# Optimization experiments

Measured on AMD Instinct MI355X. Metric: run time of the kernel, lower is better.

The kernel has to match this reference:

```python
import math
import jax
import jax.numpy as jnp
from jax import lax
import numpy as np

D_MODEL = 4096
BATCH = 2
SEQ = 8192
DEPTH = 2

EPS = 1e-6
SSD_W = 2048
SSD_HEAD_DIM = 64
SSD_HEADS = SSD_W // SSD_HEAD_DIM
SSD_GROUPS = 8
SSD_STATE = 128
SSD_CONV = 4
SSD_CHUNK = 128
SSD_CONV_DIM = SSD_W + 2 * SSD_GROUPS * SSD_STATE
SWA_W = 1024
SWA_HEAD_DIM = 64
SWA_HEADS = SWA_W // SWA_HEAD_DIM
SWA_KV_HEADS = 4
WINDOW = 128
REL_BUCKETS = 32
REL_MAX_DIST = 128
GLA_W = 1024
GLA_HEADS = 4
GLA_DV = GLA_W // GLA_HEADS
GLA_DK = GLA_DV // 2
GLA_K_TOT = GLA_HEADS * GLA_DK
GLA_RANK = 16
GLA_TAU = 16.0
GLA_CHUNK = 64
D_MIX = SSD_W + SWA_W + GLA_W
D_FF = 11008
FFN_CONV = 3
SPLIT_SIZES = (SSD_W, SSD_CONV_DIM, SSD_HEADS,
               SWA_W, SWA_KV_HEADS * SWA_HEAD_DIM, SWA_KV_HEADS * SWA_HEAD_DIM,
               GLA_K_TOT, GLA_K_TOT, GLA_W, GLA_W, GLA_RANK)
D_IN = sum(SPLIT_SIZES)


def rmsnorm(x, w):
    xf = x.astype(jnp.float32)
    y = xf * lax.rsqrt(jnp.mean(xf * xf, axis=-1, keepdims=True) + EPS)
    return (y * w.astype(jnp.float32)).astype(x.dtype)


def causal_dwconv(x, w, b):
    K = w.shape[0]
    S = x.shape[1]
    xp = jnp.pad(x, ((0, 0), (K - 1, 0), (0, 0)))
    y = b
    for i in range(K):
        y = y + xp[:, i:i + S] * w[i]
    return y


def t5_bucket(dist):
    max_exact = REL_BUCKETS // 2
    d = jnp.maximum(dist.astype(jnp.float32), 1.0)
    large = max_exact + (jnp.log(d / max_exact) / math.log(REL_MAX_DIST / max_exact)
                         * (REL_BUCKETS - max_exact)).astype(jnp.int32)
    large = jnp.minimum(large, REL_BUCKETS - 1)
    return jnp.where(dist < max_exact, dist, large)


def t5_window_bias(rel_bias):
    qi = jnp.arange(WINDOW)[:, None]
    kj = jnp.arange(2 * WINDOW)[None, :]
    dist = jnp.clip(qi + WINDOW - kj, 0, WINDOW - 1)
    b = rel_bias[t5_bucket(dist)]
    b = jnp.transpose(b, (2, 0, 1))
    return b.reshape(SWA_KV_HEADS, SWA_HEADS // SWA_KV_HEADS, WINDOW, 2 * WINDOW).astype(jnp.float32)


def ssd_chunked(x, dt, A, Bm, Cm):
    b, s, h, p = x.shape
    g, n = Bm.shape[2], Bm.shape[3]
    r = h // g
    L = SSD_CHUNK
    c = s // L
    xd = (x * dt[..., None]).reshape(b, c, L, g, r, p)
    a_cs = jnp.cumsum((dt * A).reshape(b, c, L, g, r), axis=2)
    Bc = Bm.reshape(b, c, L, g, n)
    Cc = Cm.reshape(b, c, L, g, n)
    tril = jnp.tril(jnp.ones((L, L), bool))
    seg = a_cs[:, :, :, None] - a_cs[:, :, None, :]
    decay = jnp.exp(jnp.where(tril[:, :, None, None], seg, -jnp.inf))
    cb = jnp.einsum('bclgn,bcsgn->bclsg', Cc, Bc)
    y_diag = jnp.einsum('bclsgr,bcsgrp->bclgrp', cb[..., None] * decay, xd)
    decay_to_end = jnp.exp(a_cs[:, :, -1:] - a_cs)
    states = jnp.einsum('bcsgn,bcsgrp->bcgrpn', Bc, xd * decay_to_end[..., None])
    chunk_decay = jnp.exp(a_cs[:, :, -1])

    def step(hs, inp):
        st, dec = inp
        return hs * dec[..., None, None] + st, hs

    h0 = jnp.zeros((b, g, r, p, n), jnp.float32)
    _, prev = lax.scan(step, h0, (jnp.moveaxis(states, 1, 0), jnp.moveaxis(chunk_decay, 1, 0)))
    prev = jnp.moveaxis(prev, 0, 1)
    y_off = jnp.einsum('bclgn,bcgrpn->bclgrp', Cc, prev) * jnp.exp(a_cs)[..., None]
    return (y_diag + y_off).reshape(b, s, h, p)


def ssd_mixer(z, xbc, dt_raw, conv_w, conv_b, dt_bias, a_log, d_skip, norm_w):
    Bsz, S, _ = z.shape
    f32 = jnp.float32
    xbc = jax.nn.silu(causal_dwconv(xbc, conv_w, conv_b))
    xs, Bm, Cm = jnp.split(xbc, [SSD_W, SSD_W + SSD_GROUPS * SSD_STATE], axis=-1)
    xs = xs.astype(f32).reshape(Bsz, S, SSD_HEADS, SSD_HEAD_DIM)
    Bm = Bm.astype(f32).reshape(Bsz, S, SSD_GROUPS, SSD_STATE)
    Cm = Cm.astype(f32).reshape(Bsz, S, SSD_GROUPS, SSD_STATE)
    dt = jax.nn.softplus(dt_raw.astype(f32) + dt_bias.astype(f32))
    A = -jnp.exp(a_log.astype(f32))
    y = ssd_chunked(xs, dt, A, Bm, Cm) + xs * d_skip.astype(f32)[:, None]
    y = y.reshape(Bsz, S, SSD_W) * jax.nn.silu(z.astype(f32))
    yg = y.reshape(Bsz, S, SSD_GROUPS, SSD_W // SSD_GROUPS)
    yg = yg * lax.rsqrt(jnp.mean(yg * yg, axis=-1, keepdims=True) + EPS)
    return (yg.reshape(Bsz, S, SSD_W) * norm_w.astype(f32)).astype(z.dtype)


def swa_mixer(q, k, v, sinks, bias, norm_w):
    Bsz, S, _ = q.shape
    W = WINDOW
    nb = S // W
    G = SWA_HEADS // SWA_KV_HEADS
    f32 = jnp.float32
    qb = q.reshape(Bsz, nb, W, SWA_KV_HEADS, G, SWA_HEAD_DIM)
    k = k.reshape(Bsz, S, SWA_KV_HEADS, SWA_HEAD_DIM)
    v = v.reshape(Bsz, S, SWA_KV_HEADS, SWA_HEAD_DIM)

    def band(t):
        prev = jnp.pad(t, ((0, 0), (W, 0), (0, 0), (0, 0)))[:, :S]
        shp = (Bsz, nb, W, SWA_KV_HEADS, SWA_HEAD_DIM)
        return jnp.concatenate([prev.reshape(shp), t.reshape(shp)], axis=2)

    kb, vb = band(k), band(v)
    s = jnp.einsum('bnqhgd,bnkhd->bnhgqk', qb, kb).astype(f32) * (SWA_HEAD_DIM ** -0.5) + bias
    qi = jnp.arange(W)[:, None]
    kj = jnp.arange(2 * W)[None, :]
    dist = qi + W - kj
    valid = (dist >= 0) & (dist < W)
    valid_blk = jnp.where((jnp.arange(nb) == 0)[:, None, None], valid & (kj >= W), valid)
    s = jnp.where(valid_blk[None, :, None, None], s, -jnp.inf)
    sk = sinks.astype(f32).reshape(SWA_KV_HEADS, G)[None, None, :, :, None, None]
    m = jnp.maximum(jnp.max(s, axis=-1, keepdims=True), sk)
    p = jnp.exp(s - m)
    p = p / (jnp.sum(p, axis=-1, keepdims=True) + jnp.exp(sk - m))
    o = jnp.einsum('bnhgqk,bnkhd->bnqhgd', p.astype(v.dtype), vb).reshape(Bsz, S, SWA_W)
    return rmsnorm(o, norm_w)


def gla_mixer(q, k, v, g_out, g_lr, w_gate, b_gate, norm_w):
    Bsz, S, _ = q.shape
    L = GLA_CHUNK
    c = S // L
    f32 = jnp.float32
    log_a = jax.nn.log_sigmoid(g_lr.astype(f32) @ w_gate.astype(f32) + b_gate.astype(f32)) / GLA_TAU
    shp_k = (Bsz, c, L, GLA_HEADS, GLA_DK)
    q = q.astype(f32).reshape(shp_k) * (GLA_DK ** -0.5)
    k = k.astype(f32).reshape(shp_k)
    v = v.astype(f32).reshape(Bsz, c, L, GLA_HEADS, GLA_DV)
    b_cum = jnp.cumsum(log_a.reshape(shp_k), axis=2)
    q_dec = q * jnp.exp(b_cum)
    k_inv = k * jnp.exp(-b_cum)
    causal = jnp.tril(jnp.ones((L, L), bool))
    att = jnp.where(causal, jnp.einsum('bclhk,bcshk->bchls', q_dec, k_inv), 0.0)
    o = jnp.einsum('bchls,bcshv->bclhv', att, v)
    k_end = k * jnp.exp(b_cum[:, :, -1:] - b_cum)
    states = jnp.einsum('bcshk,bcshv->bchkv', k_end, v)
    decay = jnp.exp(b_cum[:, :, -1])

    def step(st_c, inp):
        st, dec = inp
        return st_c * dec[..., None] + st, st_c

    s0 = jnp.zeros((Bsz, GLA_HEADS, GLA_DK, GLA_DV), f32)
    _, prev = lax.scan(step, s0, (jnp.moveaxis(states, 1, 0), jnp.moveaxis(decay, 1, 0)))
    prev = jnp.moveaxis(prev, 0, 1)
    o = o + jnp.einsum('bclhk,bchkv->bclhv', q_dec, prev)
    o = o.reshape(Bsz, S, GLA_HEADS, GLA_DV)
    o = o * lax.rsqrt(jnp.mean(o * o, axis=-1, keepdims=True) + EPS) * norm_w.astype(f32)
    o = o.reshape(Bsz, S, GLA_W) * jax.nn.silu(g_out.astype(f32))
    return o.astype(g_out.dtype)


def setup_inputs(seed: int = 0) -> dict:
    key = jax.random.key(seed)
    ks = jax.random.split(key, 24)
    f32 = jnp.float32
    Ld = DEPTH

    def nrm(k, shape, scale):
        return jax.random.normal(k, shape, f32) * scale

    def gain(k, shape):
        return 1.0 + 0.02 * jax.random.normal(k, shape, f32)

    dt0 = jnp.exp(jax.random.uniform(ks[5], (Ld, SSD_HEADS), f32, math.log(1e-3), math.log(1e-1)))
    dt_bias = dt0 + jnp.log(-jnp.expm1(-dt0))
    a_log = jnp.log(jax.random.uniform(ks[6], (Ld, SSD_HEADS), f32, 1.0, 16.0))
    return {
        "x": nrm(ks[0], (BATCH, SEQ, D_MODEL), 1.0),
        "attn_norm": gain(ks[1], (Ld, D_MODEL)),
        "w_in": nrm(ks[2], (Ld, D_MODEL, D_IN), D_MODEL ** -0.5),
        "ssd_conv_w": nrm(ks[3], (Ld, SSD_CONV, SSD_CONV_DIM), SSD_CONV ** -0.5),
        "ssd_conv_b": nrm(ks[4], (Ld, SSD_CONV_DIM), 0.02),
        "ssd_dt_bias": dt_bias,
        "ssd_a_log": a_log,
        "ssd_d": 1.0 + 0.1 * jax.random.normal(ks[7], (Ld, SSD_HEADS), f32),
        "ssd_norm": gain(ks[8], (Ld, SSD_W)),
        "swa_sinks": nrm(ks[9], (Ld, SWA_HEADS), 1.0),
        "swa_norm": gain(ks[10], (Ld, SWA_W)),
        "gla_w_gate": nrm(ks[11], (Ld, GLA_RANK, GLA_K_TOT), GLA_RANK ** -0.5),
        "gla_b_gate": nrm(ks[12], (Ld, GLA_K_TOT), 0.5),
        "gla_norm": gain(ks[13], (Ld, GLA_DV)),
        "w_out": nrm(ks[14], (Ld, D_MIX, D_MODEL), D_MIX ** -0.5),
        "ffn_norm": gain(ks[15], (Ld, D_MODEL)),
        "w_gate": nrm(ks[16], (Ld, D_MODEL, D_FF), D_MODEL ** -0.5),
        "w_up": nrm(ks[17], (Ld, D_MODEL, D_FF), D_MODEL ** -0.5),
        "ffn_conv_w": nrm(ks[18], (Ld, FFN_CONV, D_FF), FFN_CONV ** -0.5),
        "ffn_conv_b": nrm(ks[19], (Ld, D_FF), 0.02),
        "w_down": nrm(ks[20], (Ld, D_FF, D_MODEL), D_FF ** -0.5),
        "rel_bias": nrm(ks[21], (REL_BUCKETS, SWA_HEADS), 0.5),
        "final_norm": gain(ks[22], (D_MODEL,)),
    }


def reference(x, attn_norm, w_in, ssd_conv_w, ssd_conv_b, ssd_dt_bias, ssd_a_log, ssd_d, ssd_norm,
              swa_sinks, swa_norm, gla_w_gate, gla_b_gate, gla_norm, w_out, ffn_norm, w_gate, w_up,
              ffn_conv_w, ffn_conv_b, w_down, rel_bias, final_norm):
    bias = t5_window_bias(rel_bias)
    split_at = [int(i) for i in np.cumsum(SPLIT_SIZES)[:-1]]
    for l in range(DEPTH):
        h = rmsnorm(x, attn_norm[l])
        proj = h @ w_in[l]
        (z, xbc, dt_raw, sq, sk, sv, gq, gk, gv, gg, glr) = jnp.split(proj, split_at, axis=-1)
        y_a = ssd_mixer(z, xbc, dt_raw, ssd_conv_w[l], ssd_conv_b[l], ssd_dt_bias[l],
                        ssd_a_log[l], ssd_d[l], ssd_norm[l])
        y_b = swa_mixer(sq, sk, sv, swa_sinks[l], bias, swa_norm[l])
        y_c = gla_mixer(gq, gk, gv, gg, glr, gla_w_gate[l], gla_b_gate[l], gla_norm[l])
        x = x + jnp.concatenate([y_a, y_b, y_c], axis=-1) @ w_out[l]
        h = rmsnorm(x, ffn_norm[l])
        gate = causal_dwconv(h @ w_gate[l], ffn_conv_w[l], ffn_conv_b[l])
        x = x + (jax.nn.silu(gate) * (h @ w_up[l])) @ w_down[l]
    return rmsnorm(x, final_norm)
```

## Files before the change

### kernel.hip

```cpp
#include <hip/hip_runtime.h>
#include <cstdio>
#include <cstdint>
namespace pg8 {
#define PG8_LAS __attribute__((address_space(3)))
typedef unsigned short bf16_t;
typedef short bf16x8 __attribute__((ext_vector_type(8)));
typedef float f32x4 __attribute__((ext_vector_type(4)));
typedef unsigned u32x4 __attribute__((ext_vector_type(4)));
constexpr int BM = 256, BK = 64, HALF = 128, HTB = HALF * BK * 2  , STAGE_BYTES = 8 * HTB, NXCD = 8, WGM = 8;

__host__ __device__ __forceinline__ int lds_byte(int r, int c) { const int st = (r >> 4) * 2 + (c >> 5), rr = r & 15, cc = c & 31, ob = rr * 64 + cc * 2; return st * 1024 + (ob ^ (((ob >> 9) & 1) << 5)); }
__host__ __device__ __forceinline__ void stage_rc(int b, int& R, int& C) { const int st = b / 1024, sb = b % 1024, swz = sb ^ (((sb >> 9) & 1) << 5); R = (st >> 1) * 16 + swz / 64; C = (st & 1) * 32 + (swz % 64) / 2; }
__host__ __device__ __forceinline__ int perm32(int rho) { const int n = rho >> 4, i = rho & 15; return 8 * (i >> 2) + 4 * n + (i & 3); }

struct Unit { int pm, pn; };
struct Gemm { const bf16_t* A; const bf16_t* Bt; int M, N, K; };

struct StaticOrder {
    int nM, nN, nwg, G, c, wgm;
    __host__ __device__ void init(int M, int N, int G_, int c_, int wgm_ = WGM) { nM = M / BM; nN = N / BM; nwg = nM * nN; G = G_; c = c_; wgm = wgm_; }
    __host__ __device__ bool next(int i, Unit& u) const {
        const long L = (long)i * G + c; if (L >= nwg) return false;
        int wgid = (int)L; { const int q = nwg / NXCD, r = nwg % NXCD, xcd = wgid % NXCD, off = wgid / NXCD; wgid = (xcd < r ? xcd * (q + 1) : r * (q + 1) + (xcd - r) * q) + off; }
        const int nig = wgm * nN, gid = wgid / nig, fm = gid * wgm, gsz = (nM - fm) < wgm ? (nM - fm) : wgm;
// ... 16 lines not shown
        for (int ai = 0; ai < 2; ++ai)
#pragma unroll
            for (int m = 0; m < 4; ++m) { bf16_t* rowp = O + (size_t)(row0 + ai * HALF + m * 16) * ldc + col0;
#pragma unroll
                for (int bj = 0; bj < 2; ++bj) { const f32x4 v0 = acc[ai][bj][m][0], v1 = acc[ai][bj][m][1];
                    u32x4 w; w.x = cvt_pk_bf16(v0[0], v0[1]); w.y = cvt_pk_bf16(v0[2], v0[3]); w.z = cvt_pk_bf16(v1[0], v1[1]); w.w = cvt_pk_bf16(v1[2], v1[3]);
                    *(u32x4*)(rowp + bj * HALF) = w; } }
    }
};
template <int CTRL> __device__ __forceinline__ float dpp_old(float old, float v) { return __int_as_float(__builtin_amdgcn_update_dpp(__float_as_int(old), __float_as_int(v), CTRL, 0xf, 0xf, false)); }
struct EpiGateUp {
    static constexpr bool PERM = true, AFTER_DRAIN = false;
    bf16_t* ACT; const float* cw; const float* cb; float* HTG; float* HTU; float* HBG; int dff;
    __device__ __forceinline__ void operator()(const f32x4 (&acc)[2][2][4][2], const Unit& u, int wr, int wc, int fr, int fq) const {
        const int j0 = u.pn * 128 + wc * 32 + 8 * fq;
        float w0[8], w1[8], w2[8], bb[8];
#pragma unroll
        for (int h = 0; h < 2; ++h) { const f32x4 a = *(const f32x4*)(cw + j0 + 4 * h), b = *(const f32x4*)(cw + dff + j0 + 4 * h), c = *(const f32x4*)(cw + 2 * dff + j0 + 4 * h), d = *(const f32x4*)(cb + j0 + 4 * h);
#pragma unroll
            for (int e = 0; e < 4; ++e) { w0[4 * h + e] = a[e]; w1[4 * h + e] = b[e]; w2[4 * h + e] = c[e]; bb[4 * h + e] = d[e]; } }
#pragma unroll
        for (int ai = 0; ai < 2; ++ai) {
            const int rowb = u.pm * BM + ai * HALF + wr * 64; const size_t blk = (size_t)(rowb >> 6);
#pragma unroll
            for (int m = 0; m < 4; ++m) {
                const int row = rowb + 16 * m + fr; float o[8];
#pragma unroll
                for (int n = 0; n < 2; ++n)
#pragma unroll
                    for (int e = 0; e < 4; ++e) { const int k = 4 * n + e; const float g0 = acc[ai][0][m][n][e], up = acc[ai][1][m][n][e]; const float gp = m > 0 ? acc[ai][0][m > 0 ? m - 1 : 0][n][e] : 0.f;
                        const float g1 = dpp_old<0x111>(dpp_old<0x121>(0.f, gp), g0), g2 = dpp_old<0x112>(dpp_old<0x122>(0.f, gp), g0);
                        const float gc = bb[k] + w0[k] * g2 + w1[k] * g1 + w2[k] * g0; o[k] = gc * __builtin_amdgcn_rcpf(1.f + __expf(-gc)) * up; }
                u32x4 w; w.x = cvt_pk_bf16(o[0], o[1]); w.y = cvt_pk_bf16(o[2], o[3]); w.z = cvt_pk_bf16(o[4], o[5]); w.w = cvt_pk_bf16(o[6], o[7]);
                if (!(m == 0 && fr < 2)) *(u32x4*)(ACT + (size_t)row * dff + j0) = w;
                if (m == 0 && fr < 2) { float* pg = HTG + (blk * 2 + fr) * dff + j0; float* pu = HTU + (blk * 2 + fr) * dff + j0;
                    *(f32x4*)pg = acc[ai][0][0][0]; *(f32x4*)(pg + 4) = acc[ai][0][0][1]; *(f32x4*)pu = acc[ai][1][0][0]; *(f32x4*)(pu + 4) = acc[ai][1][0][1]; }
                if (m == 3 && fr >= 14) { float* pg = HBG + (blk * 2 + (fr - 14)) * dff + j0; *(f32x4*)pg = acc[ai][0][3][0]; *(f32x4*)(pg + 4) = acc[ai][0][3][1]; }
            }
        }
    }
};
struct EpiProjConv {
    static constexpr bool PERM = true, AFTER_DRAIN = false;
    bf16_t* O; int ldc; bf16_t* XBC; const float* cw; const float* cb; float* HT; float* HB;
    __device__ __forceinline__ void operator()(const f32x4 (&acc)[2][2][4][2], const Unit& u, int wr, int wc, int fr, int fq) const {
        if (u.pn < 8 || u.pn >= 24) {
            const int row0 = u.pm * BM + wr * 64 + fr; const int col0 = u.pn * BM + wc * 32 + 8 * fq;
#pragma unroll
            for (int ai = 0; ai < 2; ++ai)
#pragma unroll
                for (int m = 0; m < 4; ++m) { bf16_t* rowp = O + (size_t)(row0 + ai * HALF + m * 16) * ldc + col0;
#pragma unroll
                    for (int bj = 0; bj < 2; ++bj) { const f32x4 v0 = acc[ai][bj][m][0], v1 = acc[ai][bj][m][1];
                        u32x4 w; w.x = cvt_pk_bf16(v0[0], v0[1]); w.y = cvt_pk_bf16(v0[2], v0[3]); w.z = cvt_pk_bf16(v1[0], v1[1]); w.w = cvt_pk_bf16(v1[2], v1[3]);
                        *(u32x4*)(rowp + bj * HALF) = w; } }
            return;
        }
#pragma unroll
        for (int bj = 0; bj < 2; ++bj) {
            const int c0 = (u.pn - 8) * BM + bj * HALF + wc * 32 + 8 * fq;
            float wv[4][8], bb[8];
#pragma unroll
            for (int h = 0; h < 2; ++h) { const f32x4 d = *(const f32x4*)(cb + c0 + 4 * h);
#pragma unroll
                for (int e = 0; e < 4; ++e) bb[4 * h + e] = d[e];
#pragma unroll
                for (int i = 0; i < 4; ++i) { const f32x4 a = *(const f32x4*)(cw + i * 4096 + c0 + 4 * h);
#pragma unroll
                    for (int e = 0; e < 4; ++e) wv[i][4 * h + e] = a[e]; } }
#pragma unroll
            for (int ai = 0; ai < 2; ++ai) {
                const int rowb = u.pm * BM + ai * HALF + wr * 64; const size_t blk = (size_t)(rowb >> 6);
#pragma unroll
                for (int m = 0; m < 4; ++m) {
                    const int row = rowb + 16 * m + fr; float o[8];
#pragma unroll
                    for (int n = 0; n < 2; ++n)
#pragma unroll
                        for (int e = 0; e < 4; ++e) { const int k = 4 * n + e; const float x0 = acc[ai][bj][m][n][e]; const float xp = m > 0 ? acc[ai][bj][m > 0 ? m - 1 : 0][n][e] : 0.f;
                            const float x1 = dpp_old<0x111>(dpp_old<0x121>(0.f, xp), x0), x2 = dpp_old<0x112>(dpp_old<0x122>(0.f, xp), x0), x3 = dpp_old<0x113>(dpp_old<0x123>(0.f, xp), x0);
                            const float a = bb[k] + wv[0][k] * x3 + wv[1][k] * x2 + wv[2][k] * x1 + wv[3][k] * x0; o[k] = a * __builtin_amdgcn_rcpf(1.f + __expf(-a)); }
                    u32x4 w; w.x = cvt_pk_bf16(o[0], o[1]); w.y = cvt_pk_bf16(o[2], o[3]); w.z = cvt_pk_bf16(o[4], o[5]); w.w = cvt_pk_bf16(o[6], o[7]);
                    if (!(m == 0 && fr < 3)) *(u32x4*)(XBC + (size_t)row * 4096 + c0) = w;
                    if (m == 0 && fr < 3) { float* p = HT + (blk * 3 + fr) * 4096 + c0; *(f32x4*)p = acc[ai][bj][0][0]; *(f32x4*)(p + 4) = acc[ai][bj][0][1]; }
                    if (m == 3 && fr >= 13) { float* p = HB + (blk * 3 + (fr - 13)) * 4096 + c0; *(f32x4*)p = acc[ai][bj][3][0]; *(f32x4*)(p + 4) = acc[ai][bj][3][1]; }
                }
            }
        }
    }
};
struct EpiRes {
    static constexpr bool PERM = false, AFTER_DRAIN = false;
    const float* base; float* out; int ldc;
    __device__ __forceinline__ void operator()(const f32x4 (&acc)[2][2][4][2], const Unit& u, int wr, int wc, int fr, int fq) const {
        const int row0 = u.pm * BM + wr * 64 + fr, col0 = u.pn * BM + wc * 32 + 4 * fq;
#pragma unroll
        for (int ai = 0; ai < 2; ++ai)
#pragma unroll
            for (int m = 0; m < 4; ++m) { const size_t off = (size_t)(row0 + ai * HALF + m * 16) * ldc + col0;
#pragma unroll
                for (int bj = 0; bj < 2; ++bj)
#pragma unroll
                    for (int n = 0; n < 2; ++n) { const f32x4 bs = *(const f32x4*)(base + off + bj * HALF + n * 16); *(f32x4*)(out + off + bj * HALF + n * 16) = bs + acc[ai][bj][m][n]; } }
    }
};
template <class Epi, class Sched, bool ALIGN_EPI = false, bool SP2 = false>
__device__ __forceinline__ void gemm_phase(PG8_LAS unsigned char* lds, const Gemm g, const Sched& S, const Epi& E) {
    const int tid = threadIdx.x, wid = __builtin_amdgcn_readfirstlane(tid >> 6), lane = tid & 63, wr = wid >> 2, wc = wid & 3, fr = lane & 15, fq = lane >> 4;
    const int K = g.K, nt = K / BK;
    unsigned voffA[2], voffB[2];
#pragma unroll
    for (int i = 0; i < 2; ++i) { int R, C; stage_rc(tid * 16 + i * 8192, R, C); const int Rb = Epi::PERM ? ((R & ~31) + perm32(R & 31)) : R;
        voffA[i] = (unsigned)(R * K + C) * 2u; voffB[i] = (unsigned)(Rb * K + C) * 2u; }
    const size_t kstep = (size_t)(BK * 2);
    const size_t hstep = (size_t)HALF * K * 2;
    const size_t tstep = 2 * hstep;
// ... 88 lines not shown
                    for (int n = 0; n < 2; ++n) acc[a][b][m][n] = (f32x4){0.f, 0.f, 0.f, 0.f};
        cur = nxt; cA = nA; cB = nB; ++ui;
        if constexpr (ALIGN_EPI) { if (wr == 1) PG8_BAR; }
    }
    PG8_WAIT_V(0);
    if constexpr (!ALIGN_EPI) { if (wr == 0) PG8_BAR; }
    PG8_BAR;
    if constexpr (Epi::AFTER_DRAIN) { E.fused(acc, cur, wr, wc, fr, fq, lds, wid, lane); S.done(cur); }
#undef PG8_SA
#undef PG8_SB
#undef PG8_STAGE
#undef PG8_LDA
#undef PG8_LDB
#undef PG8_MMA
#undef PG8_WAIT_V
#undef PG8_WAIT_L
#undef PG8_BAR
#undef PG8_SCHED
}
}

constexpr int NWAVES = 8, NTHR = NWAVES * 64;
constexpr int BATCH = 2, SEQ = 8192, M = BATCH * SEQ, DM = 4096, DEPTH = 2;
constexpr int SSD_W = 2048, SSD_H = 32, SSD_CD = 4096;
constexpr int SWA_W = 1024, SWA_H = 16;
constexpr int GLA_W = 1024, GLA_KT = 512;
constexpr int DFF = 11008, DIN = 10800, DINP = 11008, DGU = 2 * DFF;
constexpr float EPS = 1e-6f;
constexpr int C_Z = 0, C_XBC = 2048, C_DT = 6144, C_SQ = 6176, C_SK = 7200, C_SV = 7456, C_GQ = 7712, C_GK = 8224, C_GV = 8736, C_GG = 9760, C_GLR = 10784;
enum { I_X = 0, I_ATTN_NORM, I_W_IN, I_SSD_CONV_W, I_SSD_CONV_B, I_SSD_DT_BIAS, I_SSD_A_LOG, I_SSD_D, I_SSD_NORM, I_SWA_SINKS, I_SWA_NORM, I_GLA_W_GATE, I_GLA_B_GATE, I_GLA_NORM,
       I_W_OUT, I_FFN_NORM, I_W_GATE, I_W_UP, I_FFN_CONV_W, I_FFN_CONV_B, I_W_DOWN, I_REL_BIAS, I_FINAL_NORM, N_IN };

constexpr size_t MiB = 1u << 20;
constexpr size_t WS_CTL = 0, CTL_ZERO_BYTES = 1 * MiB;
constexpr size_t WS_WIN = 1 * MiB;
constexpr size_t WS_WOUT = 87 * MiB;
constexpr size_t WS_WGU = 119 * MiB;
constexpr size_t WS_WDN = 291 * MiB;
constexpr size_t WS_H = 377 * MiB;
constexpr size_t WS_R = 505 * MiB;
constexpr size_t WS_PROJ = WS_R;
constexpr size_t WS_XBC = WS_R + 344 * MiB;
constexpr size_t WS_QD = WS_R + 472 * MiB;
constexpr size_t WS_KI = WS_R + 488 * MiB;
constexpr size_t WS_DT = WS_R + 520 * MiB;
constexpr size_t WS_ACS = WS_R + 522 * MiB;
constexpr size_t WS_DEC = WS_R + 524 * MiB;
constexpr size_t WS_GDEC = WS_R + 525 * MiB;
constexpr size_t WS_ST = WS_R + 528 * MiB;
constexpr size_t WS_PV = WS_R + 656 * MiB;
constexpr size_t WS_GST = WS_R + 720 * MiB;
constexpr size_t WS_GPV = WS_R + 848 * MiB;
constexpr size_t WS_OSWA = WS_R + 912 * MiB;
constexpr size_t WS_Y = WS_R + 976 * MiB;
constexpr size_t WS_ACT = WS_R + 688 * MiB;
constexpr size_t WS_HTG = WS_R + 1032 * MiB, WS_HTU = WS_R + 1054 * MiB, WS_HBG = WS_R + 1076 * MiB;
constexpr size_t WS_XHT = WS_R + 504 * MiB, WS_XHB = WS_R + 1104 * MiB;
constexpr size_t WS_END = WS_R + 1120 * MiB;
static_assert(DEPTH == 2 && (size_t)DINP * DM * 2 == 86 * MiB && (size_t)DGU * DM * 2 == 172 * MiB && (size_t)M * DINP * 2 == 344 * MiB , "ws map");
constexpr int CW_BAR = 4096;

constexpr int RING_BYTES = 131072;
constexpr int MISC_OFF = 147456 - 256;
constexpr int LDS_BYTES = 147456;

#define GAS __attribute__((address_space(1)))
#define LAS __attribute__((address_space(3)))
// ... 426 lines not shown
    __syncthreads();
    f32x4 oacc[8];
#pragma unroll
    for (int vt = 0; vt < 8; ++vt) oacc[vt] = (f32x4){0.f, 0.f, 0.f, 0.f};
#pragma unroll
    for (int ks = 0; ks < 4; ++ks)
#pragma unroll
        for (int vt = 0; vt < 8; ++vt) oacc[vt] = mfma16(*(const LAS bf16x8*)(GPimg + (16 * (8 * vh + vt) + c) * BI_STRIDE + (32 * ks + 8 * hq) * 2), qf[ks], oacc[vt]);
#pragma unroll
    for (int ks2 = 0; ks2 < 2; ++ks2) { const bf16x8 pf = pack8(att[2 * ks2], att[2 * ks2 + 1]);
#pragma unroll
        for (int vt = 0; vt < 8; ++vt) oacc[vt] = mfma16(trfrag(Vimg, XI_STRIDE, 32 * ks2 + 4 * hq, 32 * ks2 + 16 + 4 * hq, 16 * (8 * vh + vt), lane), pf, oacc[vt]); }
    float ssq = 0.f;
#pragma unroll
    for (int vt = 0; vt < 8; ++vt) ssq += (oacc[vt].x * oacc[vt].x + oacc[vt].y * oacc[vt].y) + (oacc[vt].z * oacc[vt].z + oacc[vt].w * oacc[vt].w);
    ssq = xsum4(ssq);
    if (hq == 0) xch[w * 16 + c] = ssq;
    __syncthreads();
    const float rstd = 1.f / sqrtf((xch[w * 16 + c] + xch[(w ^ 1) * 16 + c]) * (1.f / 256.f) + EPS);
    const float* gla_norm = C.in[I_GLA_NORM] + (size_t)l * 256;
#pragma unroll
    for (int vt = 0; vt < 8; ++vt) { const int v0 = 16 * (8 * vh + vt) + 4 * hq; const f32x4 gn = *(const GAS f32x4*)(gla_norm + v0); const v2u gg = ggv[vt];
        const f32x4 o = oacc[vt]; v2u ow; ow.x = pk2(o.x * rstd * gn.x * silu_f(bflo(gg.x)), o.y * rstd * gn.y * silu_f(bfhi(gg.x))); ow.y = pk2(o.z * rstd * gn.z * silu_f(bflo(gg.y)), o.w * rstd * gn.w * silu_f(bfhi(gg.y)));
        *(GAS v2u*)(Y + row * DM + 3072 + h * 256 + v0) = ow; }
}

__device__ __forceinline__ void ssd_c1_unit(Ctx& C, int unit) {
    const int g = unit & 7, bc = unit >> 3; const size_t row0 = (size_t)bc * SSD_L;
    const int tid = C.tid, lane = C.lane, w = C.wave, c = lane & 15, hq = lane >> 4;
    LAS float* acs = (LAS float*)C.lds; LAS float* dts = acs + 512;
    LAS unsigned char* XWimg = C.lds + 4096; LAS unsigned char* Bimg = C.lds + 4096 + 128 * XI_STRIDE;
    const bf16* XBC = (const bf16*)(C.ws + WS_XBC); const float* DT = (const float*)(C.ws + WS_DT); const float* ACS = (const float*)(C.ws + WS_ACS); bf16* ST = (bf16*)(C.ws + WS_ST);
    __syncthreads();
    { const int t = tid >> 2, hh = tid & 3; acs[tid] = ACS[(row0 + t) * SSD_H + 4 * g + hh]; dts[tid] = DT[(row0 + t) * SSD_H + 4 * g + hh]; }
    __syncthreads();
#pragma unroll
    for (int it = 0; it < 8; ++it) { const int idx = tid + NTHR * it, t = idx >> 5, cg = idx & 31, hh = cg >> 3; const float wgt = __expf(acs[127 * 4 + hh] - acs[t * 4 + hh]) * dts[t * 4 + hh];
        const v4u r = *(const GAS v4u*)(XBC + (row0 + t) * SSD_CD + g * 256 + 8 * cg);
        v4u o; o.x = pk2(bflo(r.x) * wgt, bfhi(r.x) * wgt); o.y = pk2(bflo(r.y) * wgt, bfhi(r.y) * wgt); o.z = pk2(bflo(r.z) * wgt, bfhi(r.z) * wgt); o.w = pk2(bflo(r.w) * wgt, bfhi(r.w) * wgt);
        *(LAS v4u*)(XWimg + t * XI_STRIDE + 16 * cg) = o; }
#pragma unroll
    for (int it = 0; it < 4; ++it) { const int idx = tid + NTHR * it, t = idx >> 4, cg = idx & 15; *(LAS v4u*)(Bimg + t * BI_STRIDE + 16 * cg) = *(const GAS v4u*)(XBC + (row0 + t) * SSD_CD + 2048 + g * 128 + 8 * cg); }
    __syncthreads();
    const int hh = w >> 1, ph = w & 1;
    f32x4 acc[8][2];
#pragma unroll
    for (int mt = 0; mt < 8; ++mt) { acc[mt][0] = (f32x4){0.f, 0.f, 0.f, 0.f}; acc[mt][1] = (f32x4){0.f, 0.f, 0.f, 0.f}; }
#pragma unroll
    for (int ks = 0; ks < 4; ++ks) { const int r0 = 32 * ks + 8 * hq;
        const bf16x8 x0 = trfrag(XWimg, XI_STRIDE, r0, r0 + 4, hh * 64 + 32 * ph, lane), x1 = trfrag(XWimg, XI_STRIDE, r0, r0 + 4, hh * 64 + 32 * ph + 16, lane);
#pragma unroll
        for (int mt = 0; mt < 8; ++mt) { const bf16x8 bf = trfrag(Bimg, BI_STRIDE, r0, r0 + 4, 16 * mt, lane); acc[mt][0] = mfma16(bf, x0, acc[mt][0]); acc[mt][1] = mfma16(bf, x1, acc[mt][1]); } }
    bf16* sp = ST + ((size_t)bc * SSD_H + 4 * g + hh) * 8192 + 4 * hq;
#pragma unroll
    for (int mt = 0; mt < 8; ++mt)
#pragma unroll
        for (int pt = 0; pt < 2; ++pt) { v2u o; o.x = pk2(acc[mt][pt].x, acc[mt][pt].y); o.y = pk2(acc[mt][pt].z, acc[mt][pt].w); *(GAS v2u*)(sp + (size_t)(32 * ph + 16 * pt + c) * 128 + 16 * mt) = o; }
}

constexpr int SC3_X_OFF = 4096, SC3_PV_OFF = SC3_X_OFF + 128 * XI_STRIDE, SC3_PV_HEAD = 64 * BI_STRIDE;
static_assert(SC3_PV_OFF + 4 * SC3_PV_HEAD <= MISC_OFF && GC3_XCH_OFF + 512 <= MISC_OFF, "mixer LDS maps");
__device__ __forceinline__ void ssd_c3_unit(Ctx& C, int l, int unit) {
    const int g = unit & 7, bc = unit >> 3; const size_t row0 = (size_t)bc * SSD_L;
    const int tid = C.tid, lane = C.lane, w = C.wave, c = lane & 15, hq = lane >> 4;
    LAS float* acs = (LAS float*)C.lds; LAS float* dts = acs + 512;
    LAS unsigned char* Ximg = C.lds + SC3_X_OFF; LAS unsigned char* PVimg = C.lds + SC3_PV_OFF;
    const bf16* PROJ = (const bf16*)(C.ws + WS_PROJ); const bf16* XBC = (const bf16*)(C.ws + WS_XBC); const float* DT = (const float*)(C.ws + WS_DT); const float* ACS = (const float*)(C.ws + WS_ACS);
    const bf16* PV = (const bf16*)(C.ws + WS_PV); bf16* Y = (bf16*)(C.ws + WS_Y);
    const int tl = 16 * w + c; const size_t row = row0 + tl;
    __syncthreads();
    { const int t = tid >> 2, hh = tid & 3; const float a0 = ACS[(row0 + t) * SSD_H + 4 * g + hh], d0 = DT[(row0 + t) * SSD_H + 4 * g + hh];
      const bf16* pvb = PV + ((size_t)bc * SSD_H + 4 * g) * 8192;
      v4u tx[8], tp[8];
#pragma unroll
      for (int it = 0; it < 8; ++it) { const int idx = tid + NTHR * it, t2 = idx >> 5, cg = idx & 31; tx[it] = *(const GAS v4u*)(XBC + (row0 + t2) * SSD_CD + g * 256 + 8 * cg); }
#pragma unroll
      for (int it = 0; it < 8; ++it) { const int idx = tid + NTHR * it; tp[it] = *(const GAS v4u*)(pvb + (size_t)idx * 8); }
      acs[tid] = a0; dts[tid] = d0;
#pragma unroll
      for (int it = 0; it < 8; ++it) { const int idx = tid + NTHR * it, t2 = idx >> 5, cg = idx & 31; *(LAS v4u*)(Ximg + t2 * XI_STRIDE + 16 * cg) = tx[it]; }
#pragma unroll
      for (int it = 0; it < 8; ++it) { const int idx = tid + NTHR * it, pr = idx >> 4, cg = idx & 15; *(LAS v4u*)(PVimg + pr * BI_STRIDE + 16 * cg) = tp[it]; } }
    bf16x8 cf[4];
#pragma unroll
    for (int ks = 0; ks < 4; ++ks) cf[ks] = gfrag(XBC + row0 * SSD_CD + 3072 + g * 128, SSD_CD, 16 * w, 32 * ks, lane);
    f32x4 cb[8];
#pragma unroll
    for (int st = 0; st < 8; ++st) { f32x4 a = (f32x4){0.f, 0.f, 0.f, 0.f};
        if (st <= w) {
#pragma unroll
            for (int ks = 0; ks < 4; ++ks) a = mfma16(gfrag(XBC + row0 * SSD_CD + 2048 + g * 128, SSD_CD, 16 * st, 32 * ks, lane), cf[ks], a);
        }
        cb[st] = a; }
    __syncthreads();
    float* YT = (float*)(C.ws + WS_ST) + row * SSD_W + g * 256;
    float ssq = 0.f;
#pragma nounroll
    for (int hh = 0; hh < 4; ++hh) {
        v2u zz[4];
#pragma unroll
        for (int pt = 0; pt < 4; ++pt) zz[pt] = *(const GAS v2u*)(PROJ + row * DINP + C_Z + g * 256 + hh * 64 + 16 * pt + 4 * hq);
        const float acs_l = acs[tl * 4 + hh], el = __expf(acs_l);
        f32x4 ya[4];
#pragma unroll
        for (int pt = 0; pt < 4; ++pt) ya[pt] = (f32x4){0.f, 0.f, 0.f, 0.f};
#pragma unroll
        for (int ks = 0; ks < 4; ++ks)
#pragma unroll
            for (int pt = 0; pt < 4; ++pt) ya[pt] = mfma16(*(const LAS bf16x8*)(PVimg + (hh * 64 + 16 * pt + c) * BI_STRIDE + (32 * ks + 8 * hq) * 2), cf[ks], ya[pt]);
#pragma unroll
        for (int pt = 0; pt < 4; ++pt) ya[pt] = ya[pt] * el;
#pragma unroll
        for (int ks2 = 0; ks2 < 4; ++ks2) {
            if (2 * ks2 <= w) {
                f32x4 lm[2];
#pragma unroll
                for (int t2 = 0; t2 < 2; ++t2)
#pragma unroll
                    for (int r = 0; r < 4; ++r) { const int s = 32 * ks2 + 16 * t2 + 4 * hq + r; const float d = fminf(acs_l - acs[s * 4 + hh], 0.f);
                        lm[t2][r] = (s <= tl) ? cb[2 * ks2 + t2][r] * __expf(d) * dts[s * 4 + hh] : 0.f; }
                const bf16x8 pf = pack8(lm[0], lm[1]);
#pragma unroll
                for (int pt = 0; pt < 4; ++pt) ya[pt] = mfma16(trfrag(Ximg, XI_STRIDE, 32 * ks2 + 4 * hq, 32 * ks2 + 16 + 4 * hq, hh * 64 + 16 * pt, lane), pf, ya[pt]);
            }
        }
        const float Dh = C.in[I_SSD_D][l * SSD_H + 4 * g + hh];
#pragma unroll
        for (int pt = 0; pt < 4; ++pt) { const int col = hh * 64 + 16 * pt + 4 * hq; const v2u xw = *(const LAS v2u*)(Ximg + tl * XI_STRIDE + col * 2); const v2u z2 = zz[pt];
            f32x4 v; v.x = (ya[pt].x + Dh * bflo(xw.x)) * silu_f(bflo(z2.x)); v.y = (ya[pt].y + Dh * bfhi(xw.x)) * silu_f(bfhi(z2.x)); v.z = (ya[pt].z + Dh * bflo(xw.y)) * silu_f(bflo(z2.y)); v.w = (ya[pt].w + Dh * bfhi(xw.y)) * silu_f(bfhi(z2.y));
            *(GAS f32x4*)(YT + col) = v; ssq += (v.x * v.x + v.y * v.y) + (v.z * v.z + v.w * v.w); }
    }
    ssq = xsum4(ssq);
    const float rstd = 1.f / sqrtf(ssq * (1.f / 256.f) + EPS);
    const float* ssd_norm = C.in[I_SSD_NORM] + (size_t)l * SSD_W + g * 256;
    asm volatile("s_waitcnt vmcnt(0)" ::: "memory");
#pragma unroll 4
    for (int i = 0; i < 16; ++i) { const int col = 16 * i + 4 * hq; const f32x4 gn = *(const GAS f32x4*)(ssd_norm + col); const f32x4 v = *(const GAS f32x4*)(YT + col);
        v2u ow; ow.x = pk2(v.x * rstd * gn.x, v.y * rstd * gn.y); ow.y = pk2(v.z * rstd * gn.z, v.w * rstd * gn.w); *(GAS v2u*)(Y + row * DM + g * 256 + col) = ow; }
}

__device__ __forceinline__ void mix_c1_phase(Ctx& C, int l) {
    for (int u = C.bid; u < N_SSD_CU; u += C.G) ssd_c1_unit(C, u);
    for (int u = C.bid; u < N_GLA_CU; u += C.G) gla_c1_unit(C, u);
    for (int u = C.bid; u < N_SWA_UNITS; u += C.G) swa_unit_mfma(C, l, u);
}
__device__ __forceinline__ void mix_c3_phase(Ctx& C, int l) {
    for (int u = C.bid; u < N_SSD_CU; u += C.G) ssd_c3_unit(C, l, u);
    for (int u = C.bid; u < N_GLA_CU; u += C.G) gla_c3_unit(C, l, u);
}

__device__ __forceinline__ void act_fixup_phase(Ctx& C, int l) {
    bf16* ACT = (bf16*)(C.ws + WS_ACT); const float* HTG = (const float*)(C.ws + WS_HTG); const float* HTU = (const float*)(C.ws + WS_HTU); const float* HBG = (const float*)(C.ws + WS_HBG);
    const float* cw = C.in[I_FFN_CONV_W] + (size_t)l * 3 * DFF; const float* cb = C.in[I_FFN_CONV_B] + (size_t)l * DFF;
    constexpr int NC4 = DFF / 4, NIT = (M / 64) * 2 * NC4;
    for (int it = C.bid * NTHR + C.tid; it < NIT; it += C.G * NTHR) {
        const int c4 = it % NC4, ri = it / NC4, i = ri & 1, blk = ri >> 1, c0 = 4 * c4; const bool first = (blk % (SEQ / 64)) == 0;
        const f32x4 z4 = (f32x4){0.f, 0.f, 0.f, 0.f};
        const f32x4 g0 = *(const GAS f32x4*)(HTG + ((size_t)blk * 2 + i) * DFF + c0), up = *(const GAS f32x4*)(HTU + ((size_t)blk * 2 + i) * DFF + c0);
        const f32x4 pb1 = first ? z4 : *(const GAS f32x4*)(HBG + ((size_t)(blk - 1) * 2 + 1) * DFF + c0), pb0 = first ? z4 : *(const GAS f32x4*)(HBG + ((size_t)(blk - 1) * 2 + 0) * DFF + c0);
        const f32x4 g1 = i ? *(const GAS f32x4*)(HTG + ((size_t)blk * 2 + 0) * DFF + c0) : pb1, g2 = i ? pb1 : pb0;
        const f32x4 w0 = *(const GAS f32x4*)(cw + c0), w1 = *(const GAS f32x4*)(cw + DFF + c0), w2 = *(const GAS f32x4*)(cw + 2 * DFF + c0), bb = *(const GAS f32x4*)(cb + c0);
        f32x4 o;
#pragma unroll
        for (int e = 0; e < 4; ++e) { const float gc = bb[e] + w0[e] * g2[e] + w1[e] * g1[e] + w2[e] * g0[e]; o[e] = silu_f(gc) * up[e]; }
        v2u ow; ow.x = pk2(o.x, o.y); ow.y = pk2(o.z, o.w); *(GAS v2u*)(ACT + (size_t)(64 * blk + i) * DFF + c0) = ow;
    }
}

constexpr int PH_PER_LAYER = 11, PH_FINAL = DEPTH * PH_PER_LAYER, N_PHASES = PH_FINAL + 1;
#ifndef WGM_DOWN
#define WGM_DOWN 4
// ... 50 lines not shown
            pg8::EpiGateUp E{(bf16*)(args.ws + WS_ACT), args.in[I_FFN_CONV_W] + (size_t)l * 3 * DFF, args.in[I_FFN_CONV_B] + (size_t)l * DFF, (float*)(args.ws + WS_HTG), (float*)(args.ws + WS_HTU), (float*)(args.ws + WS_HBG), DFF}; \
            pg8::gemm_phase<pg8::EpiGateUp, pg8::StaticOrder, true, true>(C.lds, g, S, E); \
        } \
        SEAM(pb + 8); \
        if (IN(pb + 9)) act_fixup_phase(C, l); \
        SEAM(pb + 9); \
        if (IN(pb + 10)) { \
            pg8::Gemm g{(const bf16*)(args.ws + WS_ACT), (const bf16*)(args.ws + WS_WDN), M, DM, DFF}; pg8::StaticOrder S; S.init(M, DM, C.G, C.bid, WGM_DOWN); \
            pg8::EpiRes E{xres, xres, DM}; \
            pg8::gemm_phase<pg8::EpiRes, pg8::StaticOrder, true, true>(C.lds, g, S, E); \
        } \
        SEAM(pb + 10); \
     \
    } while (0)
    LAYER_BODY(0);
    LAYER_BODY(1);
#undef LAYER_BODY
    if (IN(PH_FINAL)) final_norm_phase(C, xres, args.in[I_FINAL_NORM]);
#undef IN
#undef SEAM
}

extern "C" void kernel_launch(void* const* d_in, const int* in_sizes, int n_in, void* d_out, int out_size, void* d_ws, size_t ws_size, hipStream_t stream) {
    static int grid = 0;
    if (grid == 0) {
        if (n_in != N_IN || out_size != M * DM || ws_size < WS_END) { fprintf(stderr, "kernel_launch: unexpected shapes (n_in %d, out %d, ws %zu < %zu)\n", n_in, out_size, ws_size, (size_t)WS_END); grid = -1; return; }
        int dev = 0, cus = 0, per_cu = 0;
        if (hipGetDevice(&dev) != hipSuccess || hipDeviceGetAttribute(&cus, hipDeviceAttributeMultiprocessorCount, dev) != hipSuccess) { grid = -1; return; }
        if (hipFuncSetAttribute((const void*)fwd_kernel, hipFuncAttributeMaxDynamicSharedMemorySize, LDS_BYTES) != hipSuccess) { fprintf(stderr, "kernel_launch: hipFuncSetAttribute failed\n"); grid = -1; return; }
        if (hipOccupancyMaxActiveBlocksPerMultiprocessor(&per_cu, (const void*)fwd_kernel, NTHR, LDS_BYTES) != hipSuccess || per_cu < 1) { fprintf(stderr, "kernel_launch: occupancy query says %d\n", per_cu); (void)hipGetLastError(); grid = -1; return; }
        grid = cus;
    }
    if (grid < 0) return;
    if (hipMemsetAsync((char*)d_ws + WS_CTL, 0, CTL_ZERO_BYTES, stream) != hipSuccess) return;
    Args a{};
    for (int i = 0; i < N_IN; ++i) a.in[i] = (const float*)d_in[i];
    a.out = (float*)d_out; a.ws = (unsigned char*)d_ws; a.pad = 0;
#if MK_ONE_LAUNCH
    a.ph_lo = 0; a.ph_hi = N_PHASES; a.li = 0;
    hipLaunchKernelGGL(fwd_kernel, dim3(grid), dim3(NTHR), LDS_BYTES, stream, a);
#else
    for (int p = 0; p < N_PHASES; ++p) { a.ph_lo = p; a.ph_hi = p + 1; a.li = p;
        hipLaunchKernelGGL(fwd_kernel, dim3(grid), dim3(NTHR), LDS_BYTES, stream, a); }
#endif
}
```

Measured before the change: 11.96 ms.

## Use nontemporal GEMM epilogue stores, keep SSD output in registers, shrink control memset

Several unrelated changes. The GEMM epilogue stores for the projection, conv and activation outputs become nontemporal. The SSD chunk scan's acs/dts LDS arrays are transposed to head-major order so four consecutive entries can be read as one vector. The pre-norm SSD output is kept packed as bf16 in registers instead of being written to global scratch and read back after a vmcnt wait. The per-launch memset is shrunk to only the barrier words actually used. The bf16 packing before the norm adds a rounding step, nontemporal stores may hurt if the data is re-read soon, and holding the outputs in registers raises register pressure.

```diff
diff --git a/kernel.hip b/kernel.hip
--- a/kernel.hip
+++ b/kernel.hip
@@ -72,7 +72,7 @@
                         const float g1 = dpp_old<0x111>(dpp_old<0x121>(0.f, gp), g0), g2 = dpp_old<0x112>(dpp_old<0x122>(0.f, gp), g0);
                         const float gc = bb[k] + w0[k] * g2 + w1[k] * g1 + w2[k] * g0; o[k] = gc * __builtin_amdgcn_rcpf(1.f + __expf(-gc)) * up; }
                 u32x4 w; w.x = cvt_pk_bf16(o[0], o[1]); w.y = cvt_pk_bf16(o[2], o[3]); w.z = cvt_pk_bf16(o[4], o[5]); w.w = cvt_pk_bf16(o[6], o[7]);
-                if (!(m == 0 && fr < 2)) *(u32x4*)(ACT + (size_t)row * dff + j0) = w;
+                if (!(m == 0 && fr < 2)) __builtin_nontemporal_store(w, (u32x4*)(ACT + (size_t)row * dff + j0));
                 if (m == 0 && fr < 2) { float* pg = HTG + (blk * 2 + fr) * dff + j0; float* pu = HTU + (blk * 2 + fr) * dff + j0;
                     *(f32x4*)pg = acc[ai][0][0][0]; *(f32x4*)(pg + 4) = acc[ai][0][0][1]; *(f32x4*)pu = acc[ai][1][0][0]; *(f32x4*)(pu + 4) = acc[ai][1][0][1]; }
                 if (m == 3 && fr >= 14) { float* pg = HBG + (blk * 2 + (fr - 14)) * dff + j0; *(f32x4*)pg = acc[ai][0][3][0]; *(f32x4*)(pg + 4) = acc[ai][0][3][1]; }
@@ -93,7 +93,7 @@
 #pragma unroll
                     for (int bj = 0; bj < 2; ++bj) { const f32x4 v0 = acc[ai][bj][m][0], v1 = acc[ai][bj][m][1];
                         u32x4 w; w.x = cvt_pk_bf16(v0[0], v0[1]); w.y = cvt_pk_bf16(v0[2], v0[3]); w.z = cvt_pk_bf16(v1[0], v1[1]); w.w = cvt_pk_bf16(v1[2], v1[3]);
-                        *(u32x4*)(rowp + bj * HALF) = w; } }
+                        __builtin_nontemporal_store(w, (u32x4*)(rowp + bj * HALF)); } }
             return;
         }
 #pragma unroll
@@ -121,7 +121,7 @@
                             const float x1 = dpp_old<0x111>(dpp_old<0x121>(0.f, xp), x0), x2 = dpp_old<0x112>(dpp_old<0x122>(0.f, xp), x0), x3 = dpp_old<0x113>(dpp_old<0x123>(0.f, xp), x0);
                             const float a = bb[k] + wv[0][k] * x3 + wv[1][k] * x2 + wv[2][k] * x1 + wv[3][k] * x0; o[k] = a * __builtin_amdgcn_rcpf(1.f + __expf(-a)); }
                     u32x4 w; w.x = cvt_pk_bf16(o[0], o[1]); w.y = cvt_pk_bf16(o[2], o[3]); w.z = cvt_pk_bf16(o[4], o[5]); w.w = cvt_pk_bf16(o[6], o[7]);
-                    if (!(m == 0 && fr < 3)) *(u32x4*)(XBC + (size_t)row * 4096 + c0) = w;
+                    if (!(m == 0 && fr < 3)) __builtin_nontemporal_store(w, (u32x4*)(XBC + (size_t)row * 4096 + c0));
                     if (m == 0 && fr < 3) { float* p = HT + (blk * 3 + fr) * 4096 + c0; *(f32x4*)p = acc[ai][bj][0][0]; *(f32x4*)(p + 4) = acc[ai][bj][0][1]; }
                     if (m == 3 && fr >= 13) { float* p = HB + (blk * 3 + (fr - 13)) * 4096 + c0; *(f32x4*)p = acc[ai][bj][3][0]; *(f32x4*)(p + 4) = acc[ai][bj][3][1]; }
                 }
@@ -276,7 +276,7 @@
        I_W_OUT, I_FFN_NORM, I_W_GATE, I_W_UP, I_FFN_CONV_W, I_FFN_CONV_B, I_W_DOWN, I_REL_BIAS, I_FINAL_NORM, N_IN };
 
 constexpr size_t MiB = 1u << 20;
-constexpr size_t WS_CTL = 0, CTL_ZERO_BYTES = 1 * MiB;
+constexpr size_t WS_CTL = 0, CTL_BYTES = 1 * MiB;
 constexpr size_t WS_WIN = 1 * MiB;
 constexpr size_t WS_WOUT = 87 * MiB;
 constexpr size_t WS_WGU = 119 * MiB;
@@ -769,10 +769,10 @@
     LAS unsigned char* XWimg = C.lds + 4096; LAS unsigned char* Bimg = C.lds + 4096 + 128 * XI_STRIDE;
     const bf16* XBC = (const bf16*)(C.ws + WS_XBC); const float* DT = (const float*)(C.ws + WS_DT); const float* ACS = (const float*)(C.ws + WS_ACS); bf16* ST = (bf16*)(C.ws + WS_ST);
     __syncthreads();
-    { const int t = tid >> 2, hh = tid & 3; acs[tid] = ACS[(row0 + t) * SSD_H + 4 * g + hh]; dts[tid] = DT[(row0 + t) * SSD_H + 4 * g + hh]; }
-    __syncthreads();
-#pragma unroll
-    for (int it = 0; it < 8; ++it) { const int idx = tid + NTHR * it, t = idx >> 5, cg = idx & 31, hh = cg >> 3; const float wgt = __expf(acs[127 * 4 + hh] - acs[t * 4 + hh]) * dts[t * 4 + hh];
+    { const int t = tid >> 2, hh = tid & 3; acs[hh * 128 + t] = ACS[(row0 + t) * SSD_H + 4 * g + hh]; dts[hh * 128 + t] = DT[(row0 + t) * SSD_H + 4 * g + hh]; }
+    __syncthreads();
+#pragma unroll
+    for (int it = 0; it < 8; ++it) { const int idx = tid + NTHR * it, t = idx >> 5, cg = idx & 31, hh = cg >> 3; const float wgt = __expf(acs[hh * 128 + 127] - acs[hh * 128 + t]) * dts[hh * 128 + t];
         const v4u r = *(const GAS v4u*)(XBC + (row0 + t) * SSD_CD + g * 256 + 8 * cg);
         v4u o; o.x = pk2(bflo(r.x) * wgt, bfhi(r.x) * wgt); o.y = pk2(bflo(r.y) * wgt, bfhi(r.y) * wgt); o.z = pk2(bflo(r.z) * wgt, bfhi(r.z) * wgt); o.w = pk2(bflo(r.w) * wgt, bfhi(r.w) * wgt);
         *(LAS v4u*)(XWimg + t * XI_STRIDE + 16 * cg) = o; }
@@ -813,7 +813,7 @@
       for (int it = 0; it < 8; ++it) { const int idx = tid + NTHR * it, t2 = idx >> 5, cg = idx & 31; tx[it] = *(const GAS v4u*)(XBC + (row0 + t2) * SSD_CD + g * 256 + 8 * cg); }
 #pragma unroll
       for (int it = 0; it < 8; ++it) { const int idx = tid + NTHR * it; tp[it] = *(const GAS v4u*)(pvb + (size_t)idx * 8); }
-      acs[tid] = a0; dts[tid] = d0;
+      acs[(tid & 3) * 128 + (tid >> 2)] = a0; dts[(tid & 3) * 128 + (tid >> 2)] = d0;
 #pragma unroll
       for (int it = 0; it < 8; ++it) { const int idx = tid + NTHR * it, t2 = idx >> 5, cg = idx & 31; *(LAS v4u*)(Ximg + t2 * XI_STRIDE + 16 * cg) = tx[it]; }
 #pragma unroll
@@ -830,14 +830,14 @@
         }
         cb[st] = a; }
     __syncthreads();
-    float* YT = (float*)(C.ws + WS_ST) + row * SSD_W + g * 256;
+    v2u yk[4][4];
     float ssq = 0.f;
-#pragma nounroll
+#pragma unroll
     for (int hh = 0; hh < 4; ++hh) {
         v2u zz[4];
 #pragma unroll
         for (int pt = 0; pt < 4; ++pt) zz[pt] = *(const GAS v2u*)(PROJ + row * DINP + C_Z + g * 256 + hh * 64 + 16 * pt + 4 * hq);
-        const float acs_l = acs[tl * 4 + hh], el = __expf(acs_l);
+        const float acs_l = acs[hh * 128 + tl], el = __expf(acs_l);
         f32x4 ya[4];
 #pragma unroll
         for (int pt = 0; pt < 4; ++pt) ya[pt] = (f32x4){0.f, 0.f, 0.f, 0.f};
@@ -852,10 +852,9 @@
             if (2 * ks2 <= w) {
                 f32x4 lm[2];
 #pragma unroll
-                for (int t2 = 0; t2 < 2; ++t2)
-#pragma unroll
-                    for (int r = 0; r < 4; ++r) { const int s = 32 * ks2 + 16 * t2 + 4 * hq + r; const float d = fminf(acs_l - acs[s * 4 + hh], 0.f);
-                        lm[t2][r] = (s <= tl) ? cb[2 * ks2 + t2][r] * __expf(d) * dts[s * 4 + hh] : 0.f; }
+                for (int t2 = 0; t2 < 2; ++t2) { const int s0 = 32 * ks2 + 16 * t2 + 4 * hq; const f32x4 as4 = *(const LAS f32x4*)(acs + hh * 128 + s0), dt4 = *(const LAS f32x4*)(dts + hh * 128 + s0);
+#pragma unroll
+                    for (int r = 0; r < 4; ++r) { const float d = fminf(acs_l - as4[r], 0.f); lm[t2][r] = (s0 + r <= tl) ? cb[2 * ks2 + t2][r] * __expf(d) * dt4[r] : 0.f; } }
                 const bf16x8 pf = pack8(lm[0], lm[1]);
 #pragma unroll
                 for (int pt = 0; pt < 4; ++pt) ya[pt] = mfma16(trfrag(Ximg, XI_STRIDE, 32 * ks2 + 4 * hq, 32 * ks2 + 16 + 4 * hq, hh * 64 + 16 * pt, lane), pf, ya[pt]);
@@ -865,15 +864,16 @@
 #pragma unroll
         for (int pt = 0; pt < 4; ++pt) { const int col = hh * 64 + 16 * pt + 4 * hq; const v2u xw = *(const LAS v2u*)(Ximg + tl * XI_STRIDE + col * 2); const v2u z2 = zz[pt];
             f32x4 v; v.x = (ya[pt].x + Dh * bflo(xw.x)) * silu_f(bflo(z2.x)); v.y = (ya[pt].y + Dh * bfhi(xw.x)) * silu_f(bfhi(z2.x)); v.z = (ya[pt].z + Dh * bflo(xw.y)) * silu_f(bflo(z2.y)); v.w = (ya[pt].w + Dh * bfhi(xw.y)) * silu_f(bfhi(z2.y));
-            *(GAS f32x4*)(YT + col) = v; ssq += (v.x * v.x + v.y * v.y) + (v.z * v.z + v.w * v.w); }
+            { v2u pk; pk.x = pk2(v.x, v.y); pk.y = pk2(v.z, v.w); yk[hh][pt] = pk; } ssq += (v.x * v.x + v.y * v.y) + (v.z * v.z + v.w * v.w); }
     }
     ssq = xsum4(ssq);
     const float rstd = 1.f / sqrtf(ssq * (1.f / 256.f) + EPS);
     const float* ssd_norm = C.in[I_SSD_NORM] + (size_t)l * SSD_W + g * 256;
-    asm volatile("s_waitcnt vmcnt(0)" ::: "memory");
-#pragma unroll 4
-    for (int i = 0; i < 16; ++i) { const int col = 16 * i + 4 * hq; const f32x4 gn = *(const GAS f32x4*)(ssd_norm + col); const f32x4 v = *(const GAS f32x4*)(YT + col);
-        v2u ow; ow.x = pk2(v.x * rstd * gn.x, v.y * rstd * gn.y); ow.y = pk2(v.z * rstd * gn.z, v.w * rstd * gn.w); *(GAS v2u*)(Y + row * DM + g * 256 + col) = ow; }
+#pragma unroll
+    for (int hh = 0; hh < 4; ++hh)
+#pragma unroll
+        for (int pt = 0; pt < 4; ++pt) { const int col = hh * 64 + 16 * pt + 4 * hq; const f32x4 gn = *(const GAS f32x4*)(ssd_norm + col); const f32x4 v = (f32x4){bflo(yk[hh][pt].x), bfhi(yk[hh][pt].x), bflo(yk[hh][pt].y), bfhi(yk[hh][pt].y)};
+            v2u ow; ow.x = pk2(v.x * rstd * gn.x, v.y * rstd * gn.y); ow.y = pk2(v.z * rstd * gn.z, v.w * rstd * gn.w); *(GAS v2u*)(Y + row * DM + g * 256 + col) = ow; }
 }
 
 __device__ __forceinline__ void mix_c1_phase(Ctx& C, int l) {
@@ -990,7 +990,9 @@
         grid = cus;
     }
     if (grid < 0) return;
-    if (hipMemsetAsync((char*)d_ws + WS_CTL, 0, CTL_ZERO_BYTES, stream) != hipSuccess) return;
+    constexpr size_t kZero = (size_t)(CW_BAR + (MK_ONE_LAUNCH ? 1 : N_PHASES) * XCD_BAR_WORDS) * sizeof(unsigned);
+    static_assert(kZero <= CTL_BYTES, "control region");
+    if (hipMemsetAsync((char*)d_ws + WS_CTL, 0, kZero, stream) != hipSuccess) return;
     Args a{};
     for (int i = 0; i < N_IN; ++i) a.in[i] = (const float*)d_in[i];
     a.out = (float*)d_out; a.ws = (unsigned char*)d_ws; a.pad = 0;
```

New measurement: 11.91 ms. Within noise of the previous version (-0.4%).
